# Kernel optimization log

Hardware: AMD Instinct MI355X
Metric: run time of the kernel (lower is better)

## Reference

```python
"""Hybrid bidirectional encoder trunk: DEPTH pre-norm residual layers, each with one
parallel-head-group token mixer (differential attention | LongNet-style dilated
sliding-window attention | multi-head latent attention) followed by a gated MLP with
a centred depthwise convolution, then a final RMSNorm.

Inputs : x (BATCH, SEQ, D_MODEL) float32 plus per-layer parameters stacked on a
         leading DEPTH axis.
Output : (BATCH, SEQ, D_MODEL).
"""
import math
import jax, jax.numpy as jnp
from jax import lax
import numpy as np

D_MODEL = 1024
BATCH = 16
SEQ = 2048
DEPTH = 4

D_MIX = D_MODEL
A_HEADS = 4
A_QK_DIM = 32
A_V_DIM = 64
B_HEADS = 4
B_DIM = 64
B_CONFIGS = ((128, 1), (512, 4), (2048, 16))
B_BLOCK = 64
C_HEADS = 8
C_NOPE = 64
C_ROPE = 32
C_V = 64
C_Q_RANK = 256
C_KV_RANK = 128
ROPE_BASE = 10000.0
D_FF = 2816
CONV_W = 3
Q_BLOCK = 128
EPS = 1e-6
NEG = -1e30

A_Q_COLS = A_HEADS * 2 * A_QK_DIM
A_K_COLS = A_HEADS * 2 * A_QK_DIM
A_V_COLS = A_HEADS * A_V_DIM
B_COLS = B_HEADS * B_DIM
IN_SPLITS = (A_Q_COLS, A_K_COLS, A_V_COLS, B_COLS, B_COLS, B_COLS,
             C_Q_RANK, C_KV_RANK, C_ROPE)
N_IN = sum(IN_SPLITS)


def _alibi_slopes():
    n = A_HEADS + B_HEADS
    s = (2.0 ** (-8.0 * np.arange(1, n + 1) / n)).astype(np.float32)
    return jnp.asarray(s[0::2]), jnp.asarray(s[1::2])


def _rmsnorm(x, g):
    xf = x.astype(jnp.float32)
    y = xf * lax.rsqrt(jnp.mean(xf * xf, axis=-1, keepdims=True) + EPS)
    return (y * g.astype(jnp.float32)).astype(x.dtype)


def _heads(t, n_heads):
    b, s, _ = t.shape
    return t.reshape(b, s, n_heads, -1).transpose(0, 2, 1, 3)


def _merge_heads(t):
    b, h, s, d = t.shape
    return t.transpose(0, 2, 1, 3).reshape(b, s, h * d)


def _rope(t, cos, sin):
    half = t.shape[-1] // 2
    t1 = t[..., :half].astype(jnp.float32)
    t2 = t[..., half:].astype(jnp.float32)
    return jnp.concatenate([t1 * cos - t2 * sin, t2 * cos + t1 * sin], axis=-1).astype(t.dtype)


def _sweep_queries(block_fn, qs):
    b, h, s, _ = qs[0].shape
    nq = s // Q_BLOCK
    blocks = tuple(q.reshape(b, h, nq, Q_BLOCK, q.shape[-1]).transpose(2, 0, 1, 3, 4) for q in qs)
    out = lax.map(lambda a: block_fn(a[0], *a[1]), (jnp.arange(nq), blocks))
    return out.transpose(1, 2, 0, 3, 4).reshape(b, h, s, -1)


def _diff_attention(q1, q2, k1, k2, v, lam, slopes):
    s_len = k1.shape[2]
    scale = A_QK_DIM ** -0.5
    kpos = jnp.arange(s_len)

    def block(i, qb1, qb2):
        qpos = i * Q_BLOCK + jnp.arange(Q_BLOCK)
        dist = jnp.abs(qpos[:, None] - kpos[None, :]).astype(jnp.float32)
        bias = -slopes[:, None, None] * dist
        s1 = jnp.einsum('bhqd,bhkd->bhqk', qb1, k1).astype(jnp.float32) * scale + bias
        s2 = jnp.einsum('bhqd,bhkd->bhqk', qb2, k2).astype(jnp.float32) * scale + bias
        p = jax.nn.softmax(s1, axis=-1) - lam * jax.nn.softmax(s2, axis=-1)
        return jnp.einsum('bhqk,bhkd->bhqd', p.astype(v.dtype), v)

    return _sweep_queries(block, (q1, q2))


def _dilated_branch(q, k, v, window, dil, slopes):
    """Each query t attends to t + dil*j, |j| <= window/(2*dil), keys gathered by stride.
    Returns the branch output (B,H,S,D) and its log softmax denominator (B,H,S)."""
    b, h, s_len, d = q.shape
    half = window // (2 * dil)
    L = s_len // dil
    nb = -(-L // B_BLOCK)
    lp = nb * B_BLOCK
    scale = d ** -0.5

    def to_sub(t):
        t = t.reshape(b, h, L, dil, d).transpose(0, 1, 3, 2, 4)
        return jnp.pad(t, ((0, 0), (0, 0), (0, 0), (0, lp - L), (0, 0)))

    def band(t):
        tb = t.reshape(b, h, dil, nb, B_BLOCK, d)
        tb = jnp.pad(tb, ((0, 0), (0, 0), (0, 0), (1, 1), (0, 0), (0, 0)))
        return jnp.concatenate([tb[:, :, :, :-2], tb[:, :, :, 1:-1], tb[:, :, :, 2:]], axis=4)

    qb = to_sub(q).reshape(b, h, dil, nb, B_BLOCK, d)
    kb = band(to_sub(k))
    vb = band(to_sub(v))
    sc = jnp.einsum('bhrnqd,bhrnkd->bhrnqk', qb, kb).astype(jnp.float32) * scale
    a_idx = jnp.arange(B_BLOCK)
    c_idx = jnp.arange(3 * B_BLOCK)
    rel = c_idx[None, :] - B_BLOCK - a_idx[:, None]
    kidx = (jnp.arange(nb)[:, None, None] - 1) * B_BLOCK + c_idx[None, None, :]
    valid = (jnp.abs(rel) <= half)[None] & (kidx >= 0) & (kidx < L)
    dist = (dil * jnp.abs(rel)).astype(jnp.float32)
    bias = -slopes[:, None, None, None, None] * dist
    sc = jnp.where(valid, sc + bias, NEG)
    m = jnp.max(sc, axis=-1, keepdims=True)
    p = jnp.exp(sc - m)
    den = jnp.sum(p, axis=-1, keepdims=True)
    o = jnp.einsum('bhrnqk,bhrnkd->bhrnqd', (p / den).astype(v.dtype), vb)
    lse = (m + jnp.log(den))[..., 0]
    o = o.reshape(b, h, dil, lp, d)[:, :, :, :L].transpose(0, 1, 3, 2, 4).reshape(b, h, s_len, d)
    lse = lse.reshape(b, h, dil, lp)[:, :, :, :L].transpose(0, 1, 3, 2).reshape(b, h, s_len)
    return o, lse


def _dilated_attention(q, k, v, slopes):
    outs, lses = [], []
    for window, dil in B_CONFIGS:
        o, lse = _dilated_branch(q, k, v, window, dil, slopes)
        outs.append(o)
        lses.append(lse)
    w = jax.nn.softmax(jnp.stack(lses, axis=0), axis=0)
    o = jnp.sum(w[..., None] * jnp.stack(outs, axis=0).astype(jnp.float32), axis=0)
    return o.astype(q.dtype)


def _mla_attention(q_nope, q_rope, k_nope, k_rope, v):
    scale = (C_NOPE + C_ROPE) ** -0.5

    def block(i, qn, qr):
        s = (jnp.einsum('bhqd,bhkd->bhqk', qn, k_nope)
             + jnp.einsum('bhqr,bkr->bhqk', qr, k_rope)).astype(jnp.float32) * scale
        p = jax.nn.softmax(s, axis=-1)
        return jnp.einsum('bhqk,bhkd->bhqd', p.astype(v.dtype), v)

    return _sweep_queries(block, (q_nope, q_rope))


def setup_inputs(seed: int = 0) -> dict:
    key = jax.random.key(seed)
    ks = jax.random.split(key, 20)
    f32 = jnp.float32

    def nrm(k, shape, scale):
        return jax.random.normal(k, shape, f32) * scale

    def gain(k, shape):
        return 1.0 + 0.01 * jax.random.normal(k, shape, f32)

    return {
        "x": jax.random.normal(ks[0], (BATCH, SEQ, D_MODEL), f32),
        "w_in": nrm(ks[1], (DEPTH, D_MODEL, N_IN), D_MODEL ** -0.5),
        "g_attn": gain(ks[2], (DEPTH, D_MODEL)),
        "a_lq1": nrm(ks[3], (DEPTH, A_QK_DIM), 0.1),
        "a_lk1": nrm(ks[4], (DEPTH, A_QK_DIM), 0.1),
        "a_lq2": nrm(ks[5], (DEPTH, A_QK_DIM), 0.1),
        "a_lk2": nrm(ks[6], (DEPTH, A_QK_DIM), 0.1),
        "a_subln": gain(ks[7], (DEPTH, A_V_DIM)),
        "c_g_q": gain(ks[8], (DEPTH, C_Q_RANK)),
        "c_w_uq": nrm(ks[9], (DEPTH, C_Q_RANK, C_HEADS * (C_NOPE + C_ROPE)), C_Q_RANK ** -0.5),
        "c_g_kv": gain(ks[10], (DEPTH, C_KV_RANK)),
        "c_w_ukv": nrm(ks[11], (DEPTH, C_KV_RANK, C_HEADS * (C_NOPE + C_V)), C_KV_RANK ** -0.5),
        "w_out": nrm(ks[12], (DEPTH, D_MIX, D_MODEL), D_MIX ** -0.5),
        "g_ffn": gain(ks[13], (DEPTH, D_MODEL)),
        "w_up": nrm(ks[14], (DEPTH, D_MODEL, 2 * D_FF), D_MODEL ** -0.5),
        "conv_w": nrm(ks[15], (DEPTH, CONV_W, 2 * D_FF), CONV_W ** -0.5),
        "conv_b": nrm(ks[16], (DEPTH, 2 * D_FF), 0.01),
        "w_down": nrm(ks[17], (DEPTH, D_FF, D_MODEL), D_FF ** -0.5),
        "g_final": gain(ks[18], (D_MODEL,)),
    }


def reference(x, w_in, g_attn, a_lq1, a_lk1, a_lq2, a_lk2, a_subln, c_g_q, c_w_uq,
              c_g_kv, c_w_ukv, w_out, g_ffn, w_up, conv_w, conv_b, w_down, g_final):
    b, s_len, _ = x.shape
    slopes_a, slopes_b = _alibi_slopes()
    pos = jnp.arange(s_len, dtype=jnp.float32)
    inv_freq = ROPE_BASE ** (-jnp.arange(0, C_ROPE, 2, dtype=jnp.float32) / C_ROPE)
    ang = pos[:, None] * inv_freq[None, :]
    cos, sin = jnp.cos(ang), jnp.sin(ang)
    split_idx = [int(i) for i in np.cumsum(IN_SPLITS)[:-1]]

    for l in range(DEPTH):
        h = _rmsnorm(x, g_attn[l])
        proj = h @ w_in[l]
        a_q, a_k, a_v, b_q, b_k, b_v, c_q, c_kv, c_kr = jnp.split(proj, split_idx, axis=-1)

        a_q = a_q.reshape(b, s_len, A_HEADS, 2, A_QK_DIM).transpose(0, 2, 3, 1, 4)
        a_k = a_k.reshape(b, s_len, A_HEADS, 2, A_QK_DIM).transpose(0, 2, 3, 1, 4)
        lam_init = 0.8 - 0.6 * math.exp(-0.3 * l)
        lam = (jnp.exp(jnp.sum(a_lq1[l].astype(jnp.float32) * a_lk1[l].astype(jnp.float32)))
               - jnp.exp(jnp.sum(a_lq2[l].astype(jnp.float32) * a_lk2[l].astype(jnp.float32)))
               + lam_init)
        a_o = _diff_attention(a_q[:, :, 0], a_q[:, :, 1], a_k[:, :, 0], a_k[:, :, 1],
                              _heads(a_v, A_HEADS), lam, slopes_a)
        a_o = _rmsnorm(a_o, a_subln[l]) * (1.0 - lam_init)
        a_out = _merge_heads(a_o)

        b_o = _dilated_attention(_heads(b_q, B_HEADS), _heads(b_k, B_HEADS),
                                 _heads(b_v, B_HEADS), slopes_b)
        b_out = _merge_heads(b_o)

        cq = _rmsnorm(c_q, c_g_q[l]) @ c_w_uq[l]
        cq = cq.reshape(b, s_len, C_HEADS, C_NOPE + C_ROPE)
        q_nope = cq[..., :C_NOPE].transpose(0, 2, 1, 3)
        q_rope = _rope(cq[..., C_NOPE:], cos[:, None, :], sin[:, None, :]).transpose(0, 2, 1, 3)
        ckv = (_rmsnorm(c_kv, c_g_kv[l]) @ c_w_ukv[l]).reshape(b, s_len, C_HEADS, C_NOPE + C_V)
        k_nope = ckv[..., :C_NOPE].transpose(0, 2, 1, 3)
        c_v = ckv[..., C_NOPE:].transpose(0, 2, 1, 3)
        k_rope = _rope(c_kr, cos, sin)
        c_out = _merge_heads(_mla_attention(q_nope, q_rope, k_nope, k_rope, c_v))

        mix = jnp.concatenate([a_out, b_out, c_out], axis=-1)
        x = x + mix @ w_out[l]

        h = _rmsnorm(x, g_ffn[l])
        u = h @ w_up[l]
        up = jnp.pad(u, ((0, 0), (1, 1), (0, 0)))
        cw = conv_w[l]
        u = up[:, :-2] * cw[0] + up[:, 1:-1] * cw[1] + up[:, 2:] * cw[2] + conv_b[l]
        gate, val = u[..., :D_FF], u[..., D_FF:]
        x = x + (jax.nn.silu(gate) * val) @ w_down[l]

    return _rmsnorm(x, g_final)
```

## Files before the change

kernel.hip:

```cpp
#include <hip/hip_runtime.h>
#include <hip/hip_cooperative_groups.h>
#include <cstdint>
#include <cstdio>
namespace cg = cooperative_groups;

#define LAS __attribute__((address_space(3)))
typedef unsigned short bf16_t;
typedef short bf16x8 __attribute__((ext_vector_type(8)));
typedef short s16x4 __attribute__((ext_vector_type(4)));
typedef float f32x4 __attribute__((ext_vector_type(4)));
typedef float f32x2 __attribute__((ext_vector_type(2)));
typedef float f32x16 __attribute__((ext_vector_type(16)));
typedef unsigned u32x4 __attribute__((ext_vector_type(4)));
typedef unsigned u32x2 __attribute__((ext_vector_type(2)));
typedef __bf16 bf16x2_t __attribute__((ext_vector_type(2)));

constexpr int T_TOK = 32768, SEQ = 2048, DM = 1024, DEPTH = 4;
constexpr int NPROJ = 2048, NIN = 1952, DFF = 2816, NUP = 5632;
constexpr int NCQ = 768, NCKV = 1024;
constexpr float EPS = 1e-6f;
constexpr float LOG2E = 1.4426950408889634f;

constexpr size_t MiB = 1u << 20;
constexpr size_t WS_BAR = 0, WS_BAR_BYTES = 16384;
// ... 25 lines not shown
#define MK_DUP_BAR 1
#endif
#ifndef MK_DUP_UP
#define MK_DUP_UP 1
#endif
#ifndef MK_DUP_IN
#define MK_DUP_IN 1
#endif
#ifndef MK_DUP_AB
#define MK_DUP_AB 1
#endif
#ifndef MK_DUP_C
#define MK_DUP_C 1
#endif

struct Params {
    const float* x; const float* w_in; const float* g_attn; const float* a_lq1; const float* a_lk1; const float* a_lq2; const float* a_lk2;
    const float* a_subln; const float* c_g_q; const float* c_w_uq; const float* c_g_kv; const float* c_w_ukv; const float* w_out; const float* g_ffn;
    const float* w_up; const float* conv_w; const float* conv_b; const float* w_down; const float* g_final;
    float* out; unsigned char* ws;
};

__device__ __forceinline__ unsigned cvtpk(float lo, float hi) { f32x2 v = {lo, hi}; bf16x2_t b = __builtin_convertvector(v, bf16x2_t); return __builtin_bit_cast(unsigned, b); }
__device__ __forceinline__ float bf2f(unsigned short b) { return __uint_as_float((unsigned)b << 16); }
__device__ __forceinline__ float wave_sum(float v) {
#pragma unroll
    for (int o = 1; o < 64; o <<= 1) v += __shfl_xor(v, o);
    return v;
}
__device__ __forceinline__ float ld_agent(const float* p) { return __hip_atomic_load(p, __ATOMIC_RELAXED, __HIP_MEMORY_SCOPE_AGENT); }
template <int NS> __device__ __forceinline__ float ssq_sum(const float* p) {
    float t = 0.f;
#pragma unroll
    for (int i = 0; i < NS / 4; ++i) { const f32x4 v = *(const f32x4*)(p + 4 * i); t += (v[0] + v[1]) + (v[2] + v[3]); }
    return t;
}
__device__ __forceinline__ float fast_exp2(float x) { return __builtin_amdgcn_exp2f(x); }
__device__ __forceinline__ float fast_rcp(float x) { return __builtin_amdgcn_rcpf(x); }

namespace pg8 {
constexpr int BM = 256, BK = 64, HALF = 128, HTB = HALF * BK * 2, STAGE_BYTES = 8 * HTB, NXCD = 8, WGM = 8;
__host__ __device__ __forceinline__ int lds_byte(int r, int c) { const int st = (r >> 4) * 2 + (c >> 5), rr = r & 15, cc = c & 31, ob = rr * 64 + cc * 2; return st * 1024 + (ob ^ (((ob >> 9) & 1) << 5)); }
__host__ __device__ __forceinline__ void stage_rc(int b, int& R, int& C) { const int st = b / 1024, sb = b % 1024, swz = sb ^ (((sb >> 9) & 1) << 5); R = (st >> 1) * 16 + swz / 64; C = (st & 1) * 32 + (swz % 64) / 2; }
__host__ __device__ __forceinline__ int perm32(int rho) { const int n = rho >> 4, i = rho & 15; return 8 * (i >> 2) + 4 * n + (i & 3); }
struct Unit { int pm, pn; };
struct Gemm { const bf16_t* A; const bf16_t* Bt; int M, N, K, lda; };
// ... 115 lines not shown

struct EpiProj {
    static constexpr bool PERM = true;
    bf16_t* O; const float* ssqx; float* ssqq; float* ssqkv; const float* cost; const float* sint;
    __device__ __forceinline__ void operator()(AccRef acc, const Unit& u, int wr, int wc, int fr, int fq) const {
        const int row0 = u.pm * 256 + wr * 64 + fr, col0 = u.pn * 256 + wc * 32 + 8 * fq;
#pragma unroll
        for (int ai = 0; ai < 2; ++ai)
#pragma unroll
            for (int m = 0; m < 4; ++m) {
                const int row = row0 + ai * 128 + m * 16;
                const float rs = rsqrtf(ssq_sum<16>(ssqx + (size_t)row * 16) * (1.0f / DM) + EPS);
                bf16_t* rowp = O + (size_t)row * NPROJ + col0;
#pragma unroll
                for (int bj = 0; bj < 2; ++bj) {
                    f32x4 v0 = acc[ai][bj][m][0] * rs, v1 = acc[ai][bj][m][1] * rs;
                    if (u.pn == 6 || (u.pn == 7 && bj == 0)) {
                        float s = (v0[0] * v0[0] + v0[1] * v0[1]) + (v0[2] * v0[2] + v0[3] * v0[3]) + (v1[0] * v1[0] + v1[1] * v1[1]) + (v1[2] * v1[2] + v1[3] * v1[3]);
                        s += __shfl_xor(s, 16); s += __shfl_xor(s, 32);
                        if (fq == 0) { if (u.pn == 6) ssqq[(size_t)row * 8 + bj * 4 + wc] = s; else ssqkv[(size_t)row * 4 + wc] = s; }
                    }
                    if (u.pn == 7 && bj == 1 && wc == 0) { const int pos = row & (SEQ - 1); rope8(v0, v1, cost + pos * 16, sint + pos * 16, fq); }
                    u32x4 w; w.x = cvtpk(v0[0], v0[1]); w.y = cvtpk(v0[2], v0[3]); w.z = cvtpk(v1[0], v1[1]); w.w = cvtpk(v1[2], v1[3]);
                    *(u32x4*)(rowp + bj * 128) = w;
                }
                asm volatile("" ::: "memory");
            }
    }
};
template <bool ROPE, int NS> struct EpiMla {
    static constexpr bool PERM = true;
    bf16_t* O; int ldc; const float* ssq; float inv_n; const float* cost; const float* sint;
    __device__ __forceinline__ void operator()(AccRef acc, const Unit& u, int wr, int wc, int fr, int fq) const {
        const int row0 = u.pm * 256 + wr * 64 + fr, col0 = u.pn * 256 + wc * 32 + 8 * fq;
#pragma unroll
        for (int ai = 0; ai < 2; ++ai)
#pragma unroll
            for (int m = 0; m < 4; ++m) {
                const int row = row0 + ai * 128 + m * 16;
                const float rs = rsqrtf(ssq_sum<NS>(ssq + (size_t)row * NS) * inv_n + EPS);
                bf16_t* rowp = O + (size_t)row * ldc + col0;
#pragma unroll
                for (int bj = 0; bj < 2; ++bj) {
                    f32x4 v0 = acc[ai][bj][m][0] * rs, v1 = acc[ai][bj][m][1] * rs;
                    if (ROPE) { const int g32 = u.pn * 8 + bj * 4 + wc; if (g32 % 3 == 2) { const int pos = row & (SEQ - 1); rope8(v0, v1, cost + pos * 16, sint + pos * 16, fq); } }
                    u32x4 w; w.x = cvtpk(v0[0], v0[1]); w.y = cvtpk(v0[2], v0[3]); w.z = cvtpk(v1[0], v1[1]); w.w = cvtpk(v1[2], v1[3]);
                    *(u32x4*)(rowp + bj * 128) = w;
                }
                asm volatile("" ::: "memory");
            }
    }
};
struct EpiResid {
    static constexpr bool PERM = true;
    bf16_t* XB; float* ssq;
    __device__ __forceinline__ void operator()(AccRef acc, const Unit& u, int wr, int wc, int fr, int fq) const {
        const int row0 = u.pm * 256 + wr * 64 + fr, col0 = u.pn * 256 + wc * 32 + 8 * fq;
#pragma unroll
        for (int ai = 0; ai < 2; ++ai)
#pragma unroll
            for (int m = 0; m < 4; ++m) {
                const int row = row0 + ai * 128 + m * 16; bf16_t* rowp = XB + (size_t)row * DM + col0; float s = 0.f;
#pragma unroll
                for (int bj = 0; bj < 2; ++bj) {
                    const u32x4 xo = *(const u32x4*)(rowp + bj * 128);
                    float v[8];
#pragma unroll
                    for (int k = 0; k < 4; ++k) { v[2 * k] = __uint_as_float(xo[k] << 16) + acc[ai][bj][m][k >> 1][(2 * k) & 3]; v[2 * k + 1] = __uint_as_float(xo[k] & 0xffff0000u) + acc[ai][bj][m][k >> 1][(2 * k + 1) & 3]; }
#pragma unroll
                    for (int k = 0; k < 8; ++k) s += v[k] * v[k];
                    u32x4 w; w.x = cvtpk(v[0], v[1]); w.y = cvtpk(v[2], v[3]); w.z = cvtpk(v[4], v[5]); w.w = cvtpk(v[6], v[7]);
                    *(u32x4*)(rowp + bj * 128) = w;
                }
                s += __shfl_xor(s, 16); s += __shfl_xor(s, 32);
                if (fq == 0) ssq[(size_t)row * 16 + u.pn * 4 + wc] = s;
                asm volatile("" ::: "memory");
            }
    }
};
template <int CTRL> __device__ __forceinline__ float dpp_rot(float v) { return __int_as_float(__builtin_amdgcn_update_dpp(__float_as_int(v), __float_as_int(v), CTRL, 0xf, 0xf, false)); }
struct EpiUp {
    static constexpr bool PERM = true;
    bf16_t* ACT; bf16_t* UB; const float* ssqx; const float* cw; const float* cb;
    __device__ __forceinline__ void operator()(AccRef acc, const Unit& u, int wr, int wc, int fr, int fq) const {
        const int row0 = u.pm * 256 + wr * 64 + fr, gcol = u.pn * 128 + wc * 32 + 8 * fq;
#pragma unroll
        for (int ai = 0; ai < 2; ++ai) {
#pragma unroll
            for (int m = 0; m < 4; ++m) {
                const float rs = rsqrtf(ssq_sum<16>(ssqx + (size_t)(row0 + ai * 128 + m * 16) * 16) * (1.0f / DM) + EPS);
#pragma unroll
                for (int bj = 0; bj < 2; ++bj) { acc[ai][bj][m][0] = acc[ai][bj][m][0] * rs; acc[ai][bj][m][1] = acc[ai][bj][m][1] * rs; }
            }
            asm volatile("" ::: "memory");
            const int chunk = u.pm * 4 + ai * 2 + wr;
// ... 29 lines not shown
                        for (int m = 0; m < 4; ++m) {
                            const float gp = (fr == 0) ? (m ? pg[m - 1] : 0.f) : pg[m], gn = (fr == 15) ? (m < 3 ? ng[m + 1] : 0.f) : ng[m];
                            const float t = g0 * gp + g1 * acc[ai][0][m][n][i] + g2 * gn + gb;
                            gt[m] = t * fast_rcp(1.f + fast_exp2(-LOG2E * t));
                        }
                    }
                    asm volatile("" : "+v"(gt[0]), "+v"(gt[1]), "+v"(gt[2]), "+v"(gt[3]));
                    {
                        float pv[4], nv[4];
#pragma unroll
                        for (int m = 0; m < 4; ++m) { pv[m] = dpp_rot<0x121>(acc[ai][1][m][n][i]); nv[m] = dpp_rot<0x12F>(acc[ai][1][m][n][i]); }
#pragma unroll
                        for (int m = 0; m < 4; ++m) {
                            const float vp = (fr == 0) ? (m ? pv[m - 1] : 0.f) : pv[m], vn = (fr == 15) ? (m < 3 ? nv[m + 1] : 0.f) : nv[m];
                            const float vl = h0 * vp + h1 * acc[ai][1][m][n][i] + h2 * vn + hb;
                            const float rv = gt[m] * vl;
                            if (i & 1) wpk[m][i >> 1] = cvtpk(rlo[m], rv); else rlo[m] = rv;
                        }
                    }
                    asm volatile("" ::: "memory");
                }
#pragma unroll
                for (int m = 0; m < 4; ++m) { u32x2 w; w.x = wpk[m][0]; w.y = wpk[m][1];
                    *(u32x2*)(ACT + (size_t)(row0 + ai * 128 + m * 16) * DFF + gcol + 4 * n) = w; }
                asm volatile("" ::: "memory");
            }
        }
    }
};

constexpr int AT_BUF = 20480, AT_V = 12288, AT_TAB = 3 * AT_BUF;
__device__ __forceinline__ float xmax(float a) { auto rr = __builtin_amdgcn_permlane32_swap(__float_as_uint(a), __float_as_uint(a), false, false); return fmaxf(__uint_as_float(rr[0]), __uint_as_float(rr[1])); }
__device__ __forceinline__ float xsum(float a) { auto rr = __builtin_amdgcn_permlane32_swap(__float_as_uint(a), __float_as_uint(a), false, false); return __uint_as_float(rr[0]) + __uint_as_float(rr[1]); }
typedef short v4i16_t __attribute__((ext_vector_type(4)));
__device__ __forceinline__ s16x4 vtr(const LAS unsigned char* p) { return __builtin_bit_cast(s16x4, __builtin_amdgcn_ds_read_tr16_b64_v4i16((LAS v4i16_t*)p)); }

template <int MODE>
__device__ __forceinline__ void attn_unit(LAS unsigned char* lds, const Params& P, int layer, int b, int h, int qb) {
    constexpr int NMAP = (MODE == 1) ? 2 : 1, ND0 = (MODE == 0) ? 6 : (MODE == 1 ? 2 : 4);
    int tid = threadIdx.x; asm volatile("" : "+v"(tid));
    const int lane = tid & 63, r32 = lane & 31, hi = lane >> 5, wave = __builtin_amdgcn_readfirstlane(tid >> 6);
    const bf16_t* proj = (const bf16_t*)(P.ws + WS_PROJ); const bf16_t* cq = (const bf16_t*)(P.ws + WS_CQ); const bf16_t* ckv = (const bf16_t*)(P.ws + WS_CKV);
    bf16_t* mix = (bf16_t*)(P.ws + WS_MIX);
    const size_t rowbase = (size_t)b * SEQ; const int q0 = qb * 256;
    const bf16_t *Qp, *Kp, *Vp; int qpitch, kpitch, vpitch, ocol; float c;
    if (MODE == 0) { Qp = cq + h * 96; qpitch = NCQ; Kp = ckv + h * 128; kpitch = NCKV; Vp = ckv + h * 128 + 64; vpitch = NCKV; ocol = 512 + h * 64; c = 0.10206207261596577f * LOG2E; }
    else if (MODE == 1) { Qp = proj + h * 64; qpitch = NPROJ; Kp = proj + 256 + h * 64; kpitch = NPROJ; Vp = proj + 512 + h * 64; vpitch = NPROJ; ocol = h * 64; c = 0.17677669529663687f * LOG2E; }
    else { Qp = proj + 768 + h * 64; qpitch = NPROJ; Kp = proj + 1024 + h * 64; kpitch = NPROJ; Vp = proj + 1280 + h * 64; vpitch = NPROJ; ocol = 256 + h * 64; c = 0.125f * LOG2E; }
    int kt0 = 0, kt1 = SEQ / 64;
    if (MODE == 2) { kt0 = (q0 - 1024) / 64; if (kt0 < 0) kt0 = 0; kt1 = (q0 + 256 + 1024) / 64; if (kt1 > SEQ / 64) kt1 = SEQ / 64; }
    LAS float* tab = (LAS float*)(lds + AT_TAB);
    if (MODE != 0) {
        const float slope = (MODE == 1) ? exp2f(-(float)(2 * h + 1)) : exp2f(-(float)(2 * h + 2));
        for (int j = tid; j < 4096; j += 512) {
            const int d = (j > 2047) ? (j - 2047) : (2047 - j);
            float v = -slope * LOG2E * (float)d;
            if (MODE == 2) {
                const int mult = (d <= 64 ? 1 : 0) + (((d & 3) == 0 && d <= 256) ? 1 : 0) + (((d & 15) == 0 && d <= 1024) ? 1 : 0);
                v = (mult == 0) ? -1e30f : (mult == 1 ? v : (mult == 2 ? v + 1.0f : v + 1.5849625007211562f));
            }
            tab[j] = v;
        }
    }
    const int qpos = q0 + wave * 32 + r32;
    bf16x8 qf[NMAP][ND0];
    {
        const bf16_t* qrow = Qp + (rowbase + qpos) * qpitch + hi * 8;
#pragma unroll
        for (int mp = 0; mp < NMAP; ++mp)
#pragma unroll
            for (int d0 = 0; d0 < ND0; ++d0) qf[mp][d0] = *(const bf16x8*)(qrow + mp * 32 + d0 * 16);
    }
    u32x4 kreg, kreg2 = (u32x4){0u, 0u, 0u, 0u}, vreg;
#define AT_GLOAD(kt) do { const size_t r_ = rowbase + (size_t)(kt) * 64; \
        kreg = *(const u32x4*)(Kp + (r_ + lane) * kpitch + wave * 8); \
        if (MODE == 0 && wave < 4) kreg2 = *(const u32x4*)(proj + (r_ + lane) * NPROJ + 1920 + wave * 8); \
        vreg = *(const u32x4*)(Vp + (r_ + 16 * (wave & 3) + (lane >> 2)) * vpitch + (wave >> 2) * 32 + (lane & 3) * 8); } while (0)
#define AT_LSTORE(buf) do { LAS unsigned char* d_ = lds + (buf) * AT_BUF; \
        *(LAS u32x4*)(d_ + wave * 1024 + lane * 16) = kreg; \
        if (MODE == 0 && wave < 4) *(LAS u32x4*)(d_ + (8 + wave) * 1024 + lane * 16) = kreg2; \
        *(LAS u32x4*)(d_ + AT_V + wave * 1024 + lane * 16) = vreg; } while (0)
    float mrun[NMAP], lrun[NMAP]; f32x16 o[NMAP][2];
#pragma unroll
    for (int mp = 0; mp < NMAP; ++mp) { mrun[mp] = -1e20f; lrun[mp] = 0.f; o[mp][0] = f32x16{}; o[mp][1] = f32x16{}; }
    constexpr int NK = NMAP * ND0;
    bf16x8 kf[NK]; s16x4 vlo[4], vhi[4];
#define AT_KLOAD(bufbase, hf) do { _Pragma("unroll") for (int j_ = 0; j_ < NK; ++j_) kf[j_] = *(const LAS bf16x8*)((bufbase) + (2 * j_ + hi) * 1024 + (hf) * 512 + r32 * 16); } while (0)
#define AT_VLOAD(bufbase, hf) do { _Pragma("unroll") for (int dv_ = 0; dv_ < 2; ++dv_) _Pragma("unroll") for (int k2_ = 0; k2_ < 2; ++k2_) { \
        vlo[dv_ * 2 + k2_] = vtr((bufbase) + AT_V + vlane + dv_ * 4096 + (2 * (hf) + k2_) * 1024); vhi[dv_ * 2 + k2_] = vtr((bufbase) + AT_V + vlane + dv_ * 4096 + (2 * (hf) + k2_) * 1024 + 512); } } while (0)
    const int vlane = ((lane >> 4) & 1) * 32 + (lane & 3) * 8 + (4 * hi + ((lane & 15) >> 2)) * 64;
    AT_GLOAD(kt0); AT_LSTORE(0);
    if (kt0 + 1 < kt1) { AT_GLOAD(kt0 + 1); AT_LSTORE(1); }
    __syncthreads();
    AT_KLOAD(lds, 0);
    int bcur = 0;
    for (int kt = kt0; kt < kt1; ++kt) {
        const int bnx = (bcur == 2) ? 0 : bcur + 1, bn2 = (bnx == 2) ? 0 : bnx + 1;
        const LAS unsigned char* cur = lds + bcur * AT_BUF;
        const LAS unsigned char* nxt = lds + bnx * AT_BUF;
        if (kt + 2 < kt1) AT_GLOAD(kt + 2);
#pragma unroll
        for (int hf = 0; hf < 2; ++hf) {
            f32x16 sc[NMAP];
#pragma unroll
            for (int mp = 0; mp < NMAP; ++mp) {
                sc[mp] = f32x16{};
#pragma unroll
                for (int d0 = 0; d0 < ND0; ++d0) sc[mp] = __builtin_amdgcn_mfma_f32_32x32x16_bf16(kf[mp * ND0 + d0], qf[mp][d0], sc[mp], 0, 0, 0);
            }
            __builtin_amdgcn_sched_barrier(0);
            AT_VLOAD(cur, hf);
            if (hf == 0) AT_KLOAD(cur, 1); else if (kt + 1 < kt1) AT_KLOAD(nxt, 0);
            __builtin_amdgcn_sched_barrier(0);
            bf16x8 pw[NMAP][2];
#pragma unroll
            for (int mp = 0; mp < NMAP; ++mp) {
                f32x16& s0 = sc[mp];
                float mn;
                if (MODE != 0) {
                    if (mp) asm volatile("" ::: "memory");
                    const LAS float* tp = tab + (kt * 64 + hf * 32 + 4 * hi - qpos + 2047);
                    float rm = -3e38f;
#pragma unroll
                    for (int r = 0; r < 16; ++r) { s0[r] = s0[r] * c + tp[(r & 3) + 8 * (r >> 2)]; rm = fmaxf(rm, s0[r]); }
                    rm = xmax(rm);
                    mn = fmaxf(mrun[mp], rm);
                } else {
                    float rm = -3e38f;
#pragma unroll
                    for (int r = 0; r < 16; ++r) rm = fmaxf(rm, s0[r]);
                    rm = xmax(rm);
                    mn = fmaxf(mrun[mp], rm * c);
                }
                if (__any(mn > mrun[mp])) {
                    const float al = fast_exp2(mrun[mp] - mn); lrun[mp] *= al;
#pragma unroll
                    for (int r = 0; r < 16; ++r) { o[mp][0][r] *= al; o[mp][1][r] *= al; }
                    mrun[mp] = mn;
                }
                float ls = 0.f;
                if (MODE != 0) {
#pragma unroll
                    for (int r = 0; r < 16; ++r) { s0[r] = fast_exp2(s0[r] - mn); ls += s0[r]; }
                } else {
                    const float nm = -mn;
#pragma unroll
                    for (int r = 0; r < 16; ++r) { s0[r] = fast_exp2(__builtin_fmaf(s0[r], c, nm)); ls += s0[r]; }
                }
                lrun[mp] += ls;
                u32x4 w;
                w.x = cvtpk(s0[0], s0[1]); w.y = cvtpk(s0[2], s0[3]); w.z = cvtpk(s0[4], s0[5]); w.w = cvtpk(s0[6], s0[7]); pw[mp][0] = __builtin_bit_cast(bf16x8, w);
                w.x = cvtpk(s0[8], s0[9]); w.y = cvtpk(s0[10], s0[11]); w.z = cvtpk(s0[12], s0[13]); w.w = cvtpk(s0[14], s0[15]); pw[mp][1] = __builtin_bit_cast(bf16x8, w);
            }
#pragma unroll
            for (int dv = 0; dv < 2; ++dv)
#pragma unroll
                for (int k2 = 0; k2 < 2; ++k2) {
                    const s16x4 lo = vlo[dv * 2 + k2], hh = vhi[dv * 2 + k2];
                    const bf16x8 vf = (bf16x8){lo[0], lo[1], lo[2], lo[3], hh[0], hh[1], hh[2], hh[3]};
#pragma unroll
                    for (int mp = 0; mp < NMAP; ++mp) o[mp][dv] = __builtin_amdgcn_mfma_f32_32x32x16_bf16(vf, pw[mp][k2], o[mp][dv], 0, 0, 0);
                }
        }
        if (kt + 2 < kt1) AT_LSTORE(bn2);
        __syncthreads();
        bcur = bnx;
    }
#undef AT_KLOAD
#undef AT_VLOAD
#undef AT_GLOAD
#undef AT_LSTORE
    bf16_t* orow = mix + (rowbase + qpos) * DM + ocol + 4 * hi;
    if (MODE != 1) {
        const float inv = 1.f / xsum(lrun[0]);
#pragma unroll
        for (int d = 0; d < 2; ++d)
#pragma unroll
            for (int g = 0; g < 4; ++g) {
                u32x2 w; w.x = cvtpk(o[0][d][4 * g] * inv, o[0][d][4 * g + 1] * inv); w.y = cvtpk(o[0][d][4 * g + 2] * inv, o[0][d][4 * g + 3] * inv);
                *(u32x2*)(orow + 32 * d + 8 * g) = w;
            }
    } else {
        const float lam = __hip_atomic_load((const float*)(P.ws + WS_LAM) + layer, __ATOMIC_RELAXED, __HIP_MEMORY_SCOPE_AGENT);
        const float lam_init = 0.8f - 0.6f * expf(-0.3f * (float)layer);
        const float i1 = 1.f / xsum(lrun[0]), i2 = lam / xsum(lrun[NMAP - 1]);
        float ss = 0.f;
#pragma unroll
        for (int d = 0; d < 2; ++d)
#pragma unroll
            for (int r = 0; r < 16; ++r) { const float v = o[0][d][r] * i1 - o[NMAP - 1][d][r] * i2; o[0][d][r] = v; ss += v * v; }
        ss = xsum(ss);
        const float sc = rsqrtf(ss * (1.0f / 64.0f) + EPS) * (1.f - lam_init);
        const float* gn = P.a_subln + layer * 64 + 4 * hi;
#pragma unroll
        for (int d = 0; d < 2; ++d)
#pragma unroll
            for (int g = 0; g < 4; ++g) {
                const f32x4 gv = *(const f32x4*)(gn + 32 * d + 8 * g);
                u32x2 w; w.x = cvtpk(o[0][d][4 * g] * sc * gv[0], o[0][d][4 * g + 1] * sc * gv[1]); w.y = cvtpk(o[0][d][4 * g + 2] * sc * gv[2], o[0][d][4 * g + 3] * sc * gv[3]);
                *(u32x2*)(orow + 32 * d + 8 * g) = w;
            }
    }
}

__device__ __forceinline__ void transpose_item(const float* W, int K, int Nsrc, const float* g, bf16_t* WT, int n0_dst, int n0_src, int k0, LAS float* scr, int lane) {
#pragma unroll 8
    for (int i = 0; i < 32; ++i) { const int kk = 2 * i + (lane >> 5);
        float v = 0.f; if (n0_src >= 0) { v = W[(size_t)(k0 + kk) * Nsrc + n0_src + (lane & 31)]; if (g) v *= g[k0 + kk]; }
        scr[kk * 33 + (lane & 31)] = v; }
    asm volatile("s_waitcnt lgkmcnt(0)" ::: "memory");
    const int c = lane & 7;
#pragma unroll
    for (int j = 0; j < 4; ++j) { const int n = (lane >> 3) + 8 * j; const LAS float* s = scr + (8 * c) * 33 + n;
        u32x4 o; o.x = cvtpk(s[0 * 33], s[1 * 33]); o.y = cvtpk(s[2 * 33], s[3 * 33]); o.z = cvtpk(s[4 * 33], s[5 * 33]); o.w = cvtpk(s[6 * 33], s[7 * 33]);
        *(u32x4*)(WT + (size_t)(n0_dst + n) * K + k0 + 8 * c) = o; }
    asm volatile("s_waitcnt lgkmcnt(0)" ::: "memory");
}

__device__ __forceinline__ void zero_f32(float* p, int n) { for (int i = blockIdx.x * 512 + threadIdx.x; i < n; i += gridDim.x * 512) p[i] = 0.f; }

__device__ __forceinline__ void prologue(const Params& P, LAS unsigned char* lds) {
    const int tid = threadIdx.x, lane = tid & 63, wave = tid >> 6;
    const int gw = blockIdx.x * 8 + wave, NGW = gridDim.x * 8;
    LAS float* scr = (LAS float*)(lds + wave * 16384);
    constexpr int I_IN = 16 * 64, I_OUT = 16 * 32, I_UP = 16 * 176, I_DN = 44 * 32, I_UQ = 4 * 24, I_UKV = 2 * 32, I_L = I_IN + I_OUT + I_UP + I_DN + I_UQ + I_UKV;
    for (int it = gw; it < I_L * DEPTH; it += NGW) {
        const int l = it / I_L; int r = it % I_L;
        unsigned char* wl = P.ws + WS_W + (size_t)l * W_LAYER;
        if (r < I_IN) { const int kb = r / 64, nb = r % 64; transpose_item(P.w_in + (size_t)l * DM * NIN, DM, NIN, P.g_attn + l * DM, (bf16_t*)(wl + W_IN), nb * 32, nb < 61 ? nb * 32 : -1, kb * 64, scr, lane); continue; } r -= I_IN;
        if (r < I_OUT) { const int kb = r / 32, nb = r % 32; transpose_item(P.w_out + (size_t)l * DM * DM, DM, DM, nullptr, (bf16_t*)(wl + W_OUT), nb * 32, nb * 32, kb * 64, scr, lane); continue; } r -= I_OUT;
        if (r < I_UP) { const int kb = r / 176, nb = r % 176; const int nd = nb * 32, pn = nd >> 8, wi = nd & 255, src = (wi >> 7) * DFF + pn * 128 + (wi & 127);
            transpose_item(P.w_up + (size_t)l * DM * NUP, DM, NUP, P.g_ffn + l * DM, (bf16_t*)(wl + W_UP), nd, src, kb * 64, scr, lane); continue; } r -= I_UP;
// ... 145 lines not shown
#else
#define XBAR() xcd_barrier(xbar)
#endif
    for (int l = 0; l < DEPTH; ++l) {
        const unsigned char* wl = ws + WS_W + (size_t)l * W_LAYER;
#if !(MK_SKIP & 1)
        { pg8::Gemm g{xb, (const bf16_t*)(wl + W_IN), T_TOK, NPROJ, DM, DM}; EpiProj E{proj, ssqA, ssqQ, ssqKV, cost, sint}; pg8::gemm_phase(lds, g, E); }
#if MK_DUP_IN > 1
        { pg8::Gemm g{xb, (const bf16_t*)(wl + W_IN), T_TOK, NPROJ, DM, DM}; EpiProj E{proj, ssqA, ssqQ, ssqKV, cost, sint}; pg8::gemm_phase(lds, g, E); }
#endif
#endif
        XBAR();
#if !(MK_SKIP & 2)
        { pg8::Gemm g{proj + 1536, (const bf16_t*)(wl + W_UQ), T_TOK, NCQ, 256, NPROJ}; EpiMla<true, 8> E{cq, NCQ, ssqQ, 1.0f / 256.0f, cost, sint}; pg8::gemm_phase(lds, g, E); }
        { pg8::Gemm g{proj + 1792, (const bf16_t*)(wl + W_UKV), T_TOK, NCKV, 128, NPROJ}; EpiMla<false, 4> E{ckv, NCKV, ssqKV, 1.0f / 128.0f, cost, sint}; pg8::gemm_phase(lds, g, E); }
#if MK_DUP_MLA > 1
        { pg8::Gemm g{proj + 1536, (const bf16_t*)(wl + W_UQ), T_TOK, NCQ, 256, NPROJ}; EpiMla<true, 8> E{cq, NCQ, ssqQ, 1.0f / 256.0f, cost, sint}; pg8::gemm_phase(lds, g, E); }
        { pg8::Gemm g{proj + 1792, (const bf16_t*)(wl + W_UKV), T_TOK, NCKV, 128, NPROJ}; EpiMla<false, 4> E{ckv, NCKV, ssqKV, 1.0f / 128.0f, cost, sint}; pg8::gemm_phase(lds, g, E); }
#endif
#endif
#if !(MK_SKIP & 4)
        for (int rep_ = 0; rep_ < MK_DUP_AB; ++rep_)
        for (int u = blockIdx.x; u < 1024; u += gridDim.x) {
            if (u < 512) { attn_unit<1>(lds, P, l, u >> 5, (u >> 3) & 3, u & 7); }
            else { const int v = u - 512; int qb = v & 7; if (v >= 256) qb = (qb + 4) & 7; attn_unit<2>(lds, P, l, (v >> 5) & 15, (v >> 3) & 3, qb); }
        }
#endif
        XBAR();
#if !(MK_SKIP & 8)
        for (int rep_ = 0; rep_ < MK_DUP_C; ++rep_)
        for (int u = blockIdx.x; u < 1024; u += gridDim.x) attn_unit<0>(lds, P, l, u >> 6, (u >> 3) & 7, u & 7);
#endif
        XBAR();
#if !(MK_SKIP & 16)
        { pg8::Gemm g{mix, (const bf16_t*)(wl + W_OUT), T_TOK, DM, DM, DM}; EpiResid E{xb, ssqB}; pg8::gemm_phase(lds, g, E); }
#endif
        XBAR();
#if !(MK_SKIP & 32)
        { pg8::Gemm g{xb, (const bf16_t*)(wl + W_UP), T_TOK, NUP, DM, DM}; EpiUp E{act, ubnd, ssqB, P.conv_w + (size_t)l * 3 * NUP, P.conv_b + (size_t)l * NUP}; pg8::gemm_phase(lds, g, E); }
#if MK_DUP_UP > 1
        { pg8::Gemm g{xb, (const bf16_t*)(wl + W_UP), T_TOK, NUP, DM, DM}; EpiUp E{act, ubnd, ssqB, P.conv_w + (size_t)l * 3 * NUP, P.conv_b + (size_t)l * NUP}; pg8::gemm_phase(lds, g, E); }
#endif
#endif
        XBAR();
        ffn_fixup(P, l);
        XBAR();
#if !(MK_SKIP & 64)
        { pg8::Gemm g{act, (const bf16_t*)(wl + W_DOWN), T_TOK, DM, DFF, DFF}; EpiResid E{xb, ssqA}; pg8::gemm_phase(lds, g, E); }
#endif
        XBAR();
    }
    for (int i = blockIdx.x * 512 + threadIdx.x; i < T_TOK * (DM / 4); i += gridDim.x * 512) {
        const int row = i >> 8, c4 = i & 255;
        const float rs = rsqrtf(ssq_sum<16>(ssqA + (size_t)row * 16) * (1.0f / DM) + EPS);
// ... 29 lines not shown
```

Baseline: 6.467 ms.

## Process two query tiles per MLA attention unit and split K/V prefetch across halves

The attention unit is templated on a query-tile count NQ. MLA (mode 0) now handles 512 query rows per workgroup, so each K/V tile loaded into LDS is reused for twice as many queries and half as many units are launched. K and V global prefetches are split across the two half-iterations to spread load traffic. The row-sum reduction moves from a scalar add plus cross-lane xsum onto an MFMA against a ones vector. The weight-transpose prologue now batches its loads into registers. Store wrappers are introduced but still compile to plain stores. Costs include more registers for the doubled Q fragments and accumulators, which may reduce occupancy, and fewer work units available for load balancing.

```diff
diff --git a/kernel.hip b/kernel.hip
--- a/kernel.hip
+++ b/kernel.hip
@@ -71,6 +71,8 @@
 };
 
 __device__ __forceinline__ unsigned cvtpk(float lo, float hi) { f32x2 v = {lo, hi}; bf16x2_t b = __builtin_convertvector(v, bf16x2_t); return __builtin_bit_cast(unsigned, b); }
+__device__ __forceinline__ void st16_wt(void* p, u32x4 v) { *(u32x4*)p = v; }
+__device__ __forceinline__ void st8_wt(void* p, u32x2 v) { *(u32x2*)p = v; }
 __device__ __forceinline__ float bf2f(unsigned short b) { return __uint_as_float((unsigned)b << 16); }
 __device__ __forceinline__ float wave_sum(float v) {
 #pragma unroll
@@ -232,7 +234,7 @@
                     }
                     if (u.pn == 7 && bj == 1 && wc == 0) { const int pos = row & (SEQ - 1); rope8(v0, v1, cost + pos * 16, sint + pos * 16, fq); }
                     u32x4 w; w.x = cvtpk(v0[0], v0[1]); w.y = cvtpk(v0[2], v0[3]); w.z = cvtpk(v1[0], v1[1]); w.w = cvtpk(v1[2], v1[3]);
-                    *(u32x4*)(rowp + bj * 128) = w;
+                    st16_wt(rowp + bj * 128, w);
                 }
                 asm volatile("" ::: "memory");
             }
@@ -255,7 +257,7 @@
                     f32x4 v0 = acc[ai][bj][m][0] * rs, v1 = acc[ai][bj][m][1] * rs;
                     if (ROPE) { const int g32 = u.pn * 8 + bj * 4 + wc; if (g32 % 3 == 2) { const int pos = row & (SEQ - 1); rope8(v0, v1, cost + pos * 16, sint + pos * 16, fq); } }
                     u32x4 w; w.x = cvtpk(v0[0], v0[1]); w.y = cvtpk(v0[2], v0[3]); w.z = cvtpk(v1[0], v1[1]); w.w = cvtpk(v1[2], v1[3]);
-                    *(u32x4*)(rowp + bj * 128) = w;
+                    st16_wt(rowp + bj * 128, w);
                 }
                 asm volatile("" ::: "memory");
             }
@@ -280,7 +282,7 @@
 #pragma unroll
                     for (int k = 0; k < 8; ++k) s += v[k] * v[k];
                     u32x4 w; w.x = cvtpk(v[0], v[1]); w.y = cvtpk(v[2], v[3]); w.z = cvtpk(v[4], v[5]); w.w = cvtpk(v[6], v[7]);
-                    *(u32x4*)(rowp + bj * 128) = w;
+                    st16_wt(rowp + bj * 128, w);
                 }
                 s += __shfl_xor(s, 16); s += __shfl_xor(s, 32);
                 if (fq == 0) ssq[(size_t)row * 16 + u.pn * 4 + wc] = s;
@@ -356,7 +358,7 @@
                 }
 #pragma unroll
                 for (int m = 0; m < 4; ++m) { u32x2 w; w.x = wpk[m][0]; w.y = wpk[m][1];
-                    *(u32x2*)(ACT + (size_t)(row0 + ai * 128 + m * 16) * DFF + gcol + 4 * n) = w; }
+                    st8_wt(ACT + (size_t)(row0 + ai * 128 + m * 16) * DFF + gcol + 4 * n, w); }
                 asm volatile("" ::: "memory");
             }
         }
@@ -369,20 +371,20 @@
 typedef short v4i16_t __attribute__((ext_vector_type(4)));
 __device__ __forceinline__ s16x4 vtr(const LAS unsigned char* p) { return __builtin_bit_cast(s16x4, __builtin_amdgcn_ds_read_tr16_b64_v4i16((LAS v4i16_t*)p)); }
 
-template <int MODE>
+template <int MODE, int NQ>
 __device__ __forceinline__ void attn_unit(LAS unsigned char* lds, const Params& P, int layer, int b, int h, int qb) {
-    constexpr int NMAP = (MODE == 1) ? 2 : 1, ND0 = (MODE == 0) ? 6 : (MODE == 1 ? 2 : 4);
+    constexpr int NMAP = (MODE == 1) ? 2 : 1, ND0 = (MODE == 0) ? 6 : (MODE == 1 ? 2 : 4), NC = NQ * NMAP, QROWS = 256 * NQ;
     int tid = threadIdx.x; asm volatile("" : "+v"(tid));
     const int lane = tid & 63, r32 = lane & 31, hi = lane >> 5, wave = __builtin_amdgcn_readfirstlane(tid >> 6);
     const bf16_t* proj = (const bf16_t*)(P.ws + WS_PROJ); const bf16_t* cq = (const bf16_t*)(P.ws + WS_CQ); const bf16_t* ckv = (const bf16_t*)(P.ws + WS_CKV);
     bf16_t* mix = (bf16_t*)(P.ws + WS_MIX);
-    const size_t rowbase = (size_t)b * SEQ; const int q0 = qb * 256;
+    const size_t rowbase = (size_t)b * SEQ; const int q0 = qb * QROWS;
     const bf16_t *Qp, *Kp, *Vp; int qpitch, kpitch, vpitch, ocol; float c;
     if (MODE == 0) { Qp = cq + h * 96; qpitch = NCQ; Kp = ckv + h * 128; kpitch = NCKV; Vp = ckv + h * 128 + 64; vpitch = NCKV; ocol = 512 + h * 64; c = 0.10206207261596577f * LOG2E; }
     else if (MODE == 1) { Qp = proj + h * 64; qpitch = NPROJ; Kp = proj + 256 + h * 64; kpitch = NPROJ; Vp = proj + 512 + h * 64; vpitch = NPROJ; ocol = h * 64; c = 0.17677669529663687f * LOG2E; }
     else { Qp = proj + 768 + h * 64; qpitch = NPROJ; Kp = proj + 1024 + h * 64; kpitch = NPROJ; Vp = proj + 1280 + h * 64; vpitch = NPROJ; ocol = 256 + h * 64; c = 0.125f * LOG2E; }
     int kt0 = 0, kt1 = SEQ / 64;
-    if (MODE == 2) { kt0 = (q0 - 1024) / 64; if (kt0 < 0) kt0 = 0; kt1 = (q0 + 256 + 1024) / 64; if (kt1 > SEQ / 64) kt1 = SEQ / 64; }
+    if (MODE == 2) { kt0 = (q0 - 1024) / 64; if (kt0 < 0) kt0 = 0; kt1 = (q0 + QROWS + 1024) / 64; if (kt1 > SEQ / 64) kt1 = SEQ / 64; }
     LAS float* tab = (LAS float*)(lds + AT_TAB);
     if (MODE != 0) {
         const float slope = (MODE == 1) ? exp2f(-(float)(2 * h + 1)) : exp2f(-(float)(2 * h + 2));
@@ -396,35 +398,39 @@
             tab[j] = v;
         }
     }
-    const int qpos = q0 + wave * 32 + r32;
-    bf16x8 qf[NMAP][ND0];
-    {
-        const bf16_t* qrow = Qp + (rowbase + qpos) * qpitch + hi * 8;
+    const int qpos0 = q0 + wave * (32 * NQ) + r32;
+    bf16x8 qf[NC][ND0];
+#pragma unroll
+    for (int jq = 0; jq < NQ; ++jq) {
+        const bf16_t* qrow = Qp + (rowbase + qpos0 + 32 * jq) * qpitch + hi * 8;
 #pragma unroll
         for (int mp = 0; mp < NMAP; ++mp)
 #pragma unroll
-            for (int d0 = 0; d0 < ND0; ++d0) qf[mp][d0] = *(const bf16x8*)(qrow + mp * 32 + d0 * 16);
+            for (int d0 = 0; d0 < ND0; ++d0) qf[jq * NMAP + mp][d0] = *(const bf16x8*)(qrow + mp * 32 + d0 * 16);
     }
     u32x4 kreg, kreg2 = (u32x4){0u, 0u, 0u, 0u}, vreg;
-#define AT_GLOAD(kt) do { const size_t r_ = rowbase + (size_t)(kt) * 64; \
+#define AT_GLOADK(kt) do { const size_t r_ = rowbase + (size_t)(kt) * 64; \
         kreg = *(const u32x4*)(Kp + (r_ + lane) * kpitch + wave * 8); \
-        if (MODE == 0 && wave < 4) kreg2 = *(const u32x4*)(proj + (r_ + lane) * NPROJ + 1920 + wave * 8); \
+        if (MODE == 0 && wave < 4) kreg2 = *(const u32x4*)(proj + (r_ + lane) * NPROJ + 1920 + wave * 8); } while (0)
+#define AT_GLOADV(kt) do { const size_t r_ = rowbase + (size_t)(kt) * 64; \
         vreg = *(const u32x4*)(Vp + (r_ + 16 * (wave & 3) + (lane >> 2)) * vpitch + (wave >> 2) * 32 + (lane & 3) * 8); } while (0)
-#define AT_LSTORE(buf) do { LAS unsigned char* d_ = lds + (buf) * AT_BUF; \
+#define AT_LSTOREK(buf) do { LAS unsigned char* d_ = lds + (buf) * AT_BUF; \
         *(LAS u32x4*)(d_ + wave * 1024 + lane * 16) = kreg; \
-        if (MODE == 0 && wave < 4) *(LAS u32x4*)(d_ + (8 + wave) * 1024 + lane * 16) = kreg2; \
+        if (MODE == 0 && wave < 4) *(LAS u32x4*)(d_ + (8 + wave) * 1024 + lane * 16) = kreg2; } while (0)
+#define AT_LSTOREV(buf) do { LAS unsigned char* d_ = lds + (buf) * AT_BUF; \
         *(LAS u32x4*)(d_ + AT_V + wave * 1024 + lane * 16) = vreg; } while (0)
-    float mrun[NMAP], lrun[NMAP]; f32x16 o[NMAP][2];
-#pragma unroll
-    for (int mp = 0; mp < NMAP; ++mp) { mrun[mp] = -1e20f; lrun[mp] = 0.f; o[mp][0] = f32x16{}; o[mp][1] = f32x16{}; }
+    float mrun[NC], lrun[NC]; f32x16 o[NC][2];
+#pragma unroll
+    for (int cc = 0; cc < NC; ++cc) { mrun[cc] = -1e20f; lrun[cc] = 0.f; o[cc][0] = f32x16{}; o[cc][1] = f32x16{}; }
     constexpr int NK = NMAP * ND0;
+    const bf16x8 ones8 = (bf16x8){0x3F80, 0x3F80, 0x3F80, 0x3F80, 0x3F80, 0x3F80, 0x3F80, 0x3F80};
     bf16x8 kf[NK]; s16x4 vlo[4], vhi[4];
 #define AT_KLOAD(bufbase, hf) do { _Pragma("unroll") for (int j_ = 0; j_ < NK; ++j_) kf[j_] = *(const LAS bf16x8*)((bufbase) + (2 * j_ + hi) * 1024 + (hf) * 512 + r32 * 16); } while (0)
 #define AT_VLOAD(bufbase, hf) do { _Pragma("unroll") for (int dv_ = 0; dv_ < 2; ++dv_) _Pragma("unroll") for (int k2_ = 0; k2_ < 2; ++k2_) { \
         vlo[dv_ * 2 + k2_] = vtr((bufbase) + AT_V + vlane + dv_ * 4096 + (2 * (hf) + k2_) * 1024); vhi[dv_ * 2 + k2_] = vtr((bufbase) + AT_V + vlane + dv_ * 4096 + (2 * (hf) + k2_) * 1024 + 512); } } while (0)
     const int vlane = ((lane >> 4) & 1) * 32 + (lane & 3) * 8 + (4 * hi + ((lane & 15) >> 2)) * 64;
-    AT_GLOAD(kt0); AT_LSTORE(0);
-    if (kt0 + 1 < kt1) { AT_GLOAD(kt0 + 1); AT_LSTORE(1); }
+    AT_GLOADK(kt0); AT_GLOADV(kt0); AT_LSTOREK(0); AT_LSTOREV(0);
+    if (kt0 + 1 < kt1) { AT_GLOADK(kt0 + 1); AT_GLOADV(kt0 + 1); AT_LSTOREK(1); AT_LSTOREV(1); }
     __syncthreads();
     AT_KLOAD(lds, 0);
     int bcur = 0;
@@ -432,59 +438,59 @@
         const int bnx = (bcur == 2) ? 0 : bcur + 1, bn2 = (bnx == 2) ? 0 : bnx + 1;
         const LAS unsigned char* cur = lds + bcur * AT_BUF;
         const LAS unsigned char* nxt = lds + bnx * AT_BUF;
-        if (kt + 2 < kt1) AT_GLOAD(kt + 2);
 #pragma unroll
         for (int hf = 0; hf < 2; ++hf) {
-            f32x16 sc[NMAP];
-#pragma unroll
-            for (int mp = 0; mp < NMAP; ++mp) {
-                sc[mp] = f32x16{};
-#pragma unroll
-                for (int d0 = 0; d0 < ND0; ++d0) sc[mp] = __builtin_amdgcn_mfma_f32_32x32x16_bf16(kf[mp * ND0 + d0], qf[mp][d0], sc[mp], 0, 0, 0);
+            if (kt + 2 < kt1) { if (hf == 0) AT_GLOADK(kt + 2); else AT_GLOADV(kt + 2); }
+            f32x16 sc[NC];
+#pragma unroll
+            for (int cc = 0; cc < NC; ++cc) {
+                sc[cc] = f32x16{};
+#pragma unroll
+                for (int d0 = 0; d0 < ND0; ++d0) sc[cc] = __builtin_amdgcn_mfma_f32_32x32x16_bf16(kf[(cc % NMAP) * ND0 + d0], qf[cc][d0], sc[cc], 0, 0, 0);
             }
             __builtin_amdgcn_sched_barrier(0);
             AT_VLOAD(cur, hf);
             if (hf == 0) AT_KLOAD(cur, 1); else if (kt + 1 < kt1) AT_KLOAD(nxt, 0);
             __builtin_amdgcn_sched_barrier(0);
-            bf16x8 pw[NMAP][2];
-#pragma unroll
-            for (int mp = 0; mp < NMAP; ++mp) {
-                f32x16& s0 = sc[mp];
+            bf16x8 pw[NC][2];
+#pragma unroll
+            for (int cc = 0; cc < NC; ++cc) {
+                f32x16& s0 = sc[cc];
                 float mn;
                 if (MODE != 0) {
-                    if (mp) asm volatile("" ::: "memory");
-                    const LAS float* tp = tab + (kt * 64 + hf * 32 + 4 * hi - qpos + 2047);
+                    const LAS float* tp = tab + (kt * 64 + hf * 32 + 4 * hi - (qpos0 + 32 * (cc / NMAP)) + 2047);
                     float rm = -3e38f;
 #pragma unroll
                     for (int r = 0; r < 16; ++r) { s0[r] = s0[r] * c + tp[(r & 3) + 8 * (r >> 2)]; rm = fmaxf(rm, s0[r]); }
                     rm = xmax(rm);
-                    mn = fmaxf(mrun[mp], rm);
+                    mn = fmaxf(mrun[cc], rm);
                 } else {
                     float rm = -3e38f;
 #pragma unroll
                     for (int r = 0; r < 16; ++r) rm = fmaxf(rm, s0[r]);
                     rm = xmax(rm);
-                    mn = fmaxf(mrun[mp], rm * c);
-                }
-                if (__any(mn > mrun[mp])) {
-                    const float al = fast_exp2(mrun[mp] - mn); lrun[mp] *= al;
-#pragma unroll
-                    for (int r = 0; r < 16; ++r) { o[mp][0][r] *= al; o[mp][1][r] *= al; }
-                    mrun[mp] = mn;
-                }
-                float ls = 0.f;
+                    mn = fmaxf(mrun[cc], rm * c);
+                }
+                if (__any(mn > mrun[cc])) {
+                    const float al = fast_exp2(mrun[cc] - mn); lrun[cc] *= al;
+#pragma unroll
+                    for (int r = 0; r < 16; ++r) { o[cc][0][r] *= al; o[cc][1][r] *= al; }
+                    mrun[cc] = mn;
+                }
                 if (MODE != 0) {
 #pragma unroll
-                    for (int r = 0; r < 16; ++r) { s0[r] = fast_exp2(s0[r] - mn); ls += s0[r]; }
+                    for (int r = 0; r < 16; ++r) s0[r] = fast_exp2(s0[r] - mn);
                 } else {
                     const float nm = -mn;
 #pragma unroll
-                    for (int r = 0; r < 16; ++r) { s0[r] = fast_exp2(__builtin_fmaf(s0[r], c, nm)); ls += s0[r]; }
-                }
-                lrun[mp] += ls;
+                    for (int r = 0; r < 16; ++r) s0[r] = fast_exp2(__builtin_fmaf(s0[r], c, nm));
+                }
                 u32x4 w;
-                w.x = cvtpk(s0[0], s0[1]); w.y = cvtpk(s0[2], s0[3]); w.z = cvtpk(s0[4], s0[5]); w.w = cvtpk(s0[6], s0[7]); pw[mp][0] = __builtin_bit_cast(bf16x8, w);
-                w.x = cvtpk(s0[8], s0[9]); w.y = cvtpk(s0[10], s0[11]); w.z = cvtpk(s0[12], s0[13]); w.w = cvtpk(s0[14], s0[15]); pw[mp][1] = __builtin_bit_cast(bf16x8, w);
+                w.x = cvtpk(s0[0], s0[1]); w.y = cvtpk(s0[2], s0[3]); w.z = cvtpk(s0[4], s0[5]); w.w = cvtpk(s0[6], s0[7]); pw[cc][0] = __builtin_bit_cast(bf16x8, w);
+                w.x = cvtpk(s0[8], s0[9]); w.y = cvtpk(s0[10], s0[11]); w.z = cvtpk(s0[12], s0[13]); w.w = cvtpk(s0[14], s0[15]); pw[cc][1] = __builtin_bit_cast(bf16x8, w);
+                f32x16 t = __builtin_amdgcn_mfma_f32_32x32x16_bf16(ones8, pw[cc][0], f32x16{}, 0, 0, 0);
+                t = __builtin_amdgcn_mfma_f32_32x32x16_bf16(ones8, pw[cc][1], t, 0, 0, 0);
+                lrun[cc] += t[0];
             }
 #pragma unroll
             for (int dv = 0; dv < 2; ++dv)
@@ -493,55 +499,66 @@
                     const s16x4 lo = vlo[dv * 2 + k2], hh = vhi[dv * 2 + k2];
                     const bf16x8 vf = (bf16x8){lo[0], lo[1], lo[2], lo[3], hh[0], hh[1], hh[2], hh[3]};
 #pragma unroll
-                    for (int mp = 0; mp < NMAP; ++mp) o[mp][dv] = __builtin_amdgcn_mfma_f32_32x32x16_bf16(vf, pw[mp][k2], o[mp][dv], 0, 0, 0);
-                }
+                    for (int cc = 0; cc < NC; ++cc) o[cc][dv] = __builtin_amdgcn_mfma_f32_32x32x16_bf16(vf, pw[cc][k2], o[cc][dv], 0, 0, 0);
+                }
+            if (kt + 2 < kt1) { if (hf == 0) AT_LSTOREK(bn2); else AT_LSTOREV(bn2); }
         }
-        if (kt + 2 < kt1) AT_LSTORE(bn2);
         __syncthreads();
         bcur = bnx;
     }
 #undef AT_KLOAD
 #undef AT_VLOAD
-#undef AT_GLOAD
-#undef AT_LSTORE
-    bf16_t* orow = mix + (rowbase + qpos) * DM + ocol + 4 * hi;
+#undef AT_GLOADK
+#undef AT_GLOADV
+#undef AT_LSTOREK
+#undef AT_LSTOREV
     if (MODE != 1) {
-        const float inv = 1.f / xsum(lrun[0]);
-#pragma unroll
-        for (int d = 0; d < 2; ++d)
-#pragma unroll
-            for (int g = 0; g < 4; ++g) {
-                u32x2 w; w.x = cvtpk(o[0][d][4 * g] * inv, o[0][d][4 * g + 1] * inv); w.y = cvtpk(o[0][d][4 * g + 2] * inv, o[0][d][4 * g + 3] * inv);
-                *(u32x2*)(orow + 32 * d + 8 * g) = w;
-            }
+#pragma unroll
+        for (int jq = 0; jq < NQ; ++jq) {
+            bf16_t* orow = mix + (rowbase + qpos0 + 32 * jq) * DM + ocol + 4 * hi;
+            const float inv = 1.f / lrun[jq];
+#pragma unroll
+            for (int d = 0; d < 2; ++d)
+#pragma unroll
+                for (int g = 0; g < 4; ++g) {
+                    u32x2 w; w.x = cvtpk(o[jq][d][4 * g] * inv, o[jq][d][4 * g + 1] * inv); w.y = cvtpk(o[jq][d][4 * g + 2] * inv, o[jq][d][4 * g + 3] * inv);
+                    *(u32x2*)(orow + 32 * d + 8 * g) = w;
+                }
+        }
     } else {
+        bf16_t* orow = mix + (rowbase + qpos0) * DM + ocol + 4 * hi;
         const float lam = __hip_atomic_load((const float*)(P.ws + WS_LAM) + layer, __ATOMIC_RELAXED, __HIP_MEMORY_SCOPE_AGENT);
         const float lam_init = 0.8f - 0.6f * expf(-0.3f * (float)layer);
-        const float i1 = 1.f / xsum(lrun[0]), i2 = lam / xsum(lrun[NMAP - 1]);
+        const float i1 = 1.f / lrun[0], i2 = lam / lrun[NC - 1];
         float ss = 0.f;
 #pragma unroll
         for (int d = 0; d < 2; ++d)
 #pragma unroll
-            for (int r = 0; r < 16; ++r) { const float v = o[0][d][r] * i1 - o[NMAP - 1][d][r] * i2; o[0][d][r] = v; ss += v * v; }
+            for (int r = 0; r < 16; ++r) { const float v = o[0][d][r] * i1 - o[NC - 1][d][r] * i2; o[0][d][r] = v; ss += v * v; }
         ss = xsum(ss);
-        const float sc = rsqrtf(ss * (1.0f / 64.0f) + EPS) * (1.f - lam_init);
+        const float sc_ = rsqrtf(ss * (1.0f / 64.0f) + EPS) * (1.f - lam_init);
         const float* gn = P.a_subln + layer * 64 + 4 * hi;
 #pragma unroll
         for (int d = 0; d < 2; ++d)
 #pragma unroll
             for (int g = 0; g < 4; ++g) {
                 const f32x4 gv = *(const f32x4*)(gn + 32 * d + 8 * g);
-                u32x2 w; w.x = cvtpk(o[0][d][4 * g] * sc * gv[0], o[0][d][4 * g + 1] * sc * gv[1]); w.y = cvtpk(o[0][d][4 * g + 2] * sc * gv[2], o[0][d][4 * g + 3] * sc * gv[3]);
+                u32x2 w; w.x = cvtpk(o[0][d][4 * g] * sc_ * gv[0], o[0][d][4 * g + 1] * sc_ * gv[1]); w.y = cvtpk(o[0][d][4 * g + 2] * sc_ * gv[2], o[0][d][4 * g + 3] * sc_ * gv[3]);
                 *(u32x2*)(orow + 32 * d + 8 * g) = w;
             }
     }
 }
 
 __device__ __forceinline__ void transpose_item(const float* W, int K, int Nsrc, const float* g, bf16_t* WT, int n0_dst, int n0_src, int k0, LAS float* scr, int lane) {
-#pragma unroll 8
-    for (int i = 0; i < 32; ++i) { const int kk = 2 * i + (lane >> 5);
-        float v = 0.f; if (n0_src >= 0) { v = W[(size_t)(k0 + kk) * Nsrc + n0_src + (lane & 31)]; if (g) v *= g[k0 + kk]; }
-        scr[kk * 33 + (lane & 31)] = v; }
+    float tv[32];
+#pragma unroll
+    for (int i = 0; i < 32; ++i) { const int kk = 2 * i + (lane >> 5); tv[i] = (n0_src >= 0) ? W[(size_t)(k0 + kk) * Nsrc + n0_src + (lane & 31)] : 0.f; }
+    if (g) {
+#pragma unroll
+        for (int i = 0; i < 32; ++i) tv[i] *= g[k0 + 2 * i + (lane >> 5)];
+    }
+#pragma unroll
+    for (int i = 0; i < 32; ++i) scr[(2 * i + (lane >> 5)) * 33 + (lane & 31)] = tv[i];
     asm volatile("s_waitcnt lgkmcnt(0)" ::: "memory");
     const int c = lane & 7;
 #pragma unroll
@@ -733,14 +750,14 @@
 #if !(MK_SKIP & 4)
         for (int rep_ = 0; rep_ < MK_DUP_AB; ++rep_)
         for (int u = blockIdx.x; u < 1024; u += gridDim.x) {
-            if (u < 512) { attn_unit<1>(lds, P, l, u >> 5, (u >> 3) & 3, u & 7); }
-            else { const int v = u - 512; int qb = v & 7; if (v >= 256) qb = (qb + 4) & 7; attn_unit<2>(lds, P, l, (v >> 5) & 15, (v >> 3) & 3, qb); }
+            if (u < 512) { attn_unit<1, 1>(lds, P, l, u >> 5, (u >> 3) & 3, u & 7); }
+            else { const int v = u - 512; int qb = v & 7; if (v >= 256) qb = (qb + 4) & 7; attn_unit<2, 1>(lds, P, l, (v >> 5) & 15, (v >> 3) & 3, qb); }
         }
 #endif
         XBAR();
 #if !(MK_SKIP & 8)
         for (int rep_ = 0; rep_ < MK_DUP_C; ++rep_)
-        for (int u = blockIdx.x; u < 1024; u += gridDim.x) attn_unit<0>(lds, P, l, u >> 6, (u >> 3) & 7, u & 7);
+        for (int u = blockIdx.x; u < 512; u += gridDim.x) attn_unit<0, 2>(lds, P, l, u >> 5, (u >> 2) & 7, u & 3);
 #endif
         XBAR();
 #if !(MK_SKIP & 16)
```

Result: no change. 6.429 ms (-0.6%).
